# Optimization experiments

Measured on AMD Instinct MI355X. Metric: run time of the kernel, lower is better.

## Reference

```python
import math
import jax, jax.numpy as jnp
from jax import lax

D_MODEL = 1024
BATCH = 16
SEQ = 2048
DEPTH = 2
DEC_BATCH = 8
DEC_SEQ = 2048

HY_WIDTH = D_MODEL // 2
HY_ORDER = 2
FILT_EMB = 33
FILT_BANDS = (FILT_EMB - 1) // 2
FILT_HIDDEN = 64
DECAY_TARGET = 1e-2
FAST_DECAY_PCT = 0.3
SLOW_DECAY_PCT = 1.5
N_DIR = 2
HEAD_DIM = 64
N_Q_HEADS = (D_MODEL // 2) // HEAD_DIM
N_KV_HEADS = 2
GQA_GROUP = N_Q_HEADS // N_KV_HEADS
WINDOW = 128
BLOCK = 128
ROPE_THETA = 10000.0
ATTN_WIDTH = N_Q_HEADS * HEAD_DIM
KV_WIDTH = N_KV_HEADS * HEAD_DIM
HY_COLS = (HY_ORDER + 1) * HY_WIDTH
IN_COLS = HY_COLS + ATTN_WIDTH + 2 * KV_WIDTH + 2 * D_MODEL
SPLITS = (HY_COLS, HY_COLS + ATTN_WIDTH, HY_COLS + ATTN_WIDTH + KV_WIDTH,
          HY_COLS + ATTN_WIDTH + 2 * KV_WIDTH, HY_COLS + ATTN_WIDTH + 2 * KV_WIDTH + D_MODEL)
PEER_HEADS = 8
N_KEYS = 128
N_EXPERTS = N_KEYS * N_KEYS
PEER_TOPK = 16
PEER_QDIM = 256
PEER_HALF = PEER_QDIM // 2
PEER_CHUNK = 128
EPS = 1e-6


def rmsnorm(x, gain):
    x32 = x.astype(jnp.float32)
    y = x32 * lax.rsqrt(jnp.mean(x32 * x32, axis=-1, keepdims=True) + EPS)
    return y.astype(x.dtype) * gain


def rope(x):
    L = x.shape[1]
    inv = ROPE_THETA ** (-jnp.arange(0, HEAD_DIM, 2, dtype=jnp.float32) / HEAD_DIM)
    ang = jnp.arange(L, dtype=jnp.float32)[:, None] * inv[None, :]
    cos = jnp.cos(ang)[None, :, None, :]
    sin = jnp.sin(ang)[None, :, None, :]
    x32 = x.astype(jnp.float32)
    x1, x2 = x32[..., :HEAD_DIM // 2], x32[..., HEAD_DIM // 2:]
    return jnp.concatenate([x1 * cos - x2 * sin, x2 * cos + x1 * sin], axis=-1).astype(x.dtype)


def implicit_filters(L, w1, b1, freq, w2, b2, w3):
    f32 = jnp.float32
    t = jnp.linspace(0.0, 1.0, L, dtype=f32)[:, None]
    w = 2.0 * math.pi * jnp.arange(L, dtype=f32)[:, None] / L
    bands = jnp.linspace(1e-4, FILT_BANDS - 1, FILT_BANDS, dtype=f32)[None, :]
    z = jnp.concatenate([t, jnp.cos(bands * w), -jnp.sin(bands * w)], axis=-1)
    fr = freq.astype(f32)
    a = jnp.sin(fr * (z @ w1.astype(f32) + b1.astype(f32)))
    a = jnp.sin(fr * (a @ w2.astype(f32) + b2.astype(f32)))
    hf = (a @ w3.astype(f32)).reshape(L, HY_ORDER, N_DIR, HY_WIDTH)
    max_decay = math.log(DECAY_TARGET) / FAST_DECAY_PCT
    min_decay = math.log(DECAY_TARGET) / SLOW_DECAY_PCT
    deltas = jnp.linspace(min_decay, max_decay, HY_WIDTH, dtype=f32)
    hf = hf * jnp.exp(-t * jnp.abs(deltas))[:, None, None, :]
    h_full = jnp.concatenate([hf[:, :, 0], jnp.zeros((1, HY_ORDER, HY_WIDTH), f32), hf[:0:-1, :, 1]], axis=0)
    return jnp.fft.rfft(h_full, axis=0)


def fftconv(u, Hf, bias):
    L = u.shape[1]
    u32 = u.astype(jnp.float32)
    U = jnp.fft.rfft(u32, n=2 * L, axis=1)
    y = jnp.fft.irfft(U * Hf[None], n=2 * L, axis=1)[:, :L]
    return (y + u32 * bias.astype(jnp.float32)).astype(u.dtype)


def window_attention(q, k, v, sink):
    B, L = q.shape[0], q.shape[1]
    nb = L // BLOCK
    qb = q.reshape(B, nb, BLOCK, N_KV_HEADS, GQA_GROUP, HEAD_DIM)
    pad = ((0, 0), (BLOCK, BLOCK), (0, 0), (0, 0))
    kp = jnp.pad(k, pad).reshape(B, nb + 2, BLOCK, N_KV_HEADS, HEAD_DIM)
    vp = jnp.pad(v, pad).reshape(B, nb + 2, BLOCK, N_KV_HEADS, HEAD_DIM)
    kb = jnp.concatenate([kp[:, :-2], kp[:, 1:-1], kp[:, 2:]], axis=2)
    vb = jnp.concatenate([vp[:, :-2], vp[:, 1:-1], vp[:, 2:]], axis=2)
    s = jnp.einsum('bnqkgd,bnjkd->bnkgqj', qb, kb).astype(jnp.float32) * (HEAD_DIM ** -0.5)
    blk = jnp.arange(nb)[:, None, None] * BLOCK
    qpos = blk + jnp.arange(BLOCK)[None, :, None]
    kpos = blk - BLOCK + jnp.arange(3 * BLOCK)[None, None, :]
    valid = (jnp.abs(kpos - qpos) <= WINDOW) & (kpos >= 0) & (kpos < L)
    s = jnp.where(valid[None, :, None, None], s, -jnp.inf)
    sk = sink.astype(jnp.float32).reshape(N_KV_HEADS, GQA_GROUP)[None, None, :, :, None, None]
    m = jnp.maximum(jnp.max(s, axis=-1, keepdims=True), sk)
    p = jnp.exp(s - m)
    p = p / (jnp.sum(p, axis=-1, keepdims=True) + jnp.exp(sk - m))
    o = jnp.einsum('bnkgqj,bnjkd->bnqkgd', p.astype(v.dtype), vb)
    return o.reshape(B, L, ATTN_WIDTH)


def token_mixer(h, w_in, conv_w, conv_b, f_w1, f_b1, f_freq, f_w2, f_b2, f_w3, f_bias,
                q_gain, k_gain, sink, w_pa, w_pb, w_out):
    B, L, _ = h.shape
    z = h @ w_in
    hy, q, k, v, ga, gb = jnp.split(z, SPLITS, axis=-1)
    hp = jnp.pad(hy, ((0, 0), (1, 1), (0, 0)))
    hy = hp[:, :-2] * conv_w[0] + hp[:, 1:-1] * conv_w[1] + hp[:, 2:] * conv_w[2] + conv_b
    v0, x1, x2 = jnp.split(hy, HY_ORDER + 1, axis=-1)
    Hf = implicit_filters(L, f_w1, f_b1, f_freq, f_w2, f_b2, f_w3)
    zz = x1 * fftconv(v0, Hf[:, 0], f_bias[0])
    ya = x2 * fftconv(zz, Hf[:, 1], f_bias[1])
    q = rope(rmsnorm(q.reshape(B, L, N_Q_HEADS, HEAD_DIM), q_gain))
    k = rope(rmsnorm(k.reshape(B, L, N_KV_HEADS, HEAD_DIM), k_gain))
    v = v.reshape(B, L, N_KV_HEADS, HEAD_DIM)
    yb = window_attention(q, k, v, sink)
    merged = jax.nn.sigmoid(ga) * (ya @ w_pa) + jax.nn.sigmoid(gb) * (yb @ w_pb)
    return merged @ w_out


def peer(h, wq, k1, k2, u_tab, v_tab):
    B, L, D = h.shape
    T = B * L
    ht = h.reshape(T, D)
    q = (ht @ wq).reshape(T, PEER_HEADS, PEER_QDIM)
    s1 = jnp.einsum('thd,nd->thn', q[..., :PEER_HALF], k1).astype(jnp.float32)
    s2 = jnp.einsum('thd,nd->thn', q[..., PEER_HALF:], k2).astype(jnp.float32)
    v1, i1 = lax.top_k(s1, PEER_TOPK)
    v2, i2 = lax.top_k(s2, PEER_TOPK)
    cand = (v1[..., :, None] + v2[..., None, :]).reshape(T, PEER_HEADS, PEER_TOPK * PEER_TOPK)
    vs, ic = lax.top_k(cand, PEER_TOPK)
    e1 = jnp.take_along_axis(i1, ic // PEER_TOPK, axis=-1)
    e2 = jnp.take_along_axis(i2, ic % PEER_TOPK, axis=-1)
    idx = e1 * N_KEYS + e2
    g = jax.nn.softmax(vs, axis=-1).astype(h.dtype)
    nc = T // PEER_CHUNK

    def chunk(args):
        xc, ec, gc = args
        a = jnp.einsum('td,thkd->thk', xc, u_tab[ec])
        w = gc * jax.nn.gelu(a, approximate=False)
        return jnp.einsum('thk,thkd->td', w, v_tab[ec])

    y = lax.map(chunk, (ht.reshape(nc, PEER_CHUNK, D),
                        idx.reshape(nc, PEER_CHUNK, PEER_HEADS, PEER_TOPK),
                        g.reshape(nc, PEER_CHUNK, PEER_HEADS, PEER_TOPK)))
    return y.reshape(B, L, D)


def trunk(x, c, w_mod, b_mod, g_norm1, g_norm2, w_in, conv_w, conv_b, f_w1, f_b1, f_freq, f_w2, f_b2, f_w3,
          f_bias, q_gain, k_gain, sink, w_pa, w_pb, w_out, peer_wq, peer_k1, peer_k2, peer_u, peer_v):
    for l in range(DEPTH):
        mod = jax.nn.silu(c) @ w_mod[l] + b_mod[l]
        sh1, sc1, gt1, sh2, sc2, gt2 = [m[:, None, :] for m in jnp.split(mod, 6, axis=-1)]
        h = rmsnorm(x, g_norm1[l]) * (1.0 + sc1) + sh1
        x = x + gt1 * token_mixer(h, w_in[l], conv_w[l], conv_b[l], f_w1[l], f_b1[l], f_freq[l], f_w2[l],
                                  f_b2[l], f_w3[l], f_bias[l], q_gain[l], k_gain[l], sink[l],
                                  w_pa[l], w_pb[l], w_out[l])
        h = rmsnorm(x, g_norm2[l]) * (1.0 + sc2) + sh2
        x = x + gt2 * peer(h, peer_wq[l], peer_k1[l], peer_k2[l], peer_u[l], peer_v[l])
    return x


def setup_inputs(seed: int = 0) -> dict:
    key = jax.random.key(seed)
    ks = iter(jax.random.split(key, 32))
    f32 = jnp.float32

    def nrm(shape, scale):
        return jax.random.normal(next(ks), shape, f32) * scale

    def gain(shape):
        return 1.0 + nrm(shape, 0.02)

    D = D_MODEL
    return {
        'x_prompt': nrm((BATCH, SEQ, D), 1.0),
        'x_sample': nrm((DEC_BATCH, DEC_SEQ, D), 1.0),
        'c_prompt': nrm((BATCH, D), 1.0),
        'c_sample': nrm((DEC_BATCH, D), 1.0),
        'w_mod': nrm((DEPTH, D, 6 * D), 0.5 * D ** -0.5),
        'b_mod': nrm((DEPTH, 6 * D), 0.02),
        'g_norm1': gain((DEPTH, D)),
        'g_norm2': gain((DEPTH, D)),
        'w_in': nrm((DEPTH, D, IN_COLS), D ** -0.5),
        'conv_w': nrm((DEPTH, 3, HY_COLS), 3 ** -0.5),
        'conv_b': nrm((DEPTH, HY_COLS), 0.02),
        'f_w1': nrm((DEPTH, FILT_EMB, FILT_HIDDEN), FILT_EMB ** -0.5),
        'f_b1': nrm((DEPTH, FILT_HIDDEN), 0.02),
        'f_freq': gain((DEPTH, FILT_HIDDEN)),
        'f_w2': nrm((DEPTH, FILT_HIDDEN, FILT_HIDDEN), FILT_HIDDEN ** -0.5),
        'f_b2': nrm((DEPTH, FILT_HIDDEN), 0.02),
        'f_w3': nrm((DEPTH, FILT_HIDDEN, HY_ORDER * N_DIR * HY_WIDTH), 0.02),
        'f_bias': nrm((DEPTH, HY_ORDER, HY_WIDTH), 0.5),
        'q_gain': gain((DEPTH, HEAD_DIM)),
        'k_gain': gain((DEPTH, HEAD_DIM)),
        'sink': nrm((DEPTH, N_Q_HEADS), 0.5),
        'w_pa': nrm((DEPTH, HY_WIDTH, D), HY_WIDTH ** -0.5),
        'w_pb': nrm((DEPTH, ATTN_WIDTH, D), ATTN_WIDTH ** -0.5),
        'w_out': nrm((DEPTH, D, D), D ** -0.5),
        'peer_wq': nrm((DEPTH, D, PEER_HEADS * PEER_QDIM), D ** -0.5),
        'peer_k1': nrm((DEPTH, N_KEYS, PEER_HALF), PEER_HALF ** -0.5),
        'peer_k2': nrm((DEPTH, N_KEYS, PEER_HALF), PEER_HALF ** -0.5),
        'peer_u': nrm((DEPTH, N_EXPERTS, D), D ** -0.5),
        'peer_v': nrm((DEPTH, N_EXPERTS, D), PEER_HEADS ** -0.5),
    }


def reference(x_prompt, x_sample, c_prompt, c_sample, w_mod, b_mod, g_norm1, g_norm2, w_in, conv_w, conv_b,
              f_w1, f_b1, f_freq, f_w2, f_b2, f_w3, f_bias, q_gain, k_gain, sink, w_pa, w_pb, w_out,
              peer_wq, peer_k1, peer_k2, peer_u, peer_v):
    y_prompt = trunk(x_prompt, c_prompt, w_mod, b_mod, g_norm1, g_norm2, w_in, conv_w, conv_b, f_w1, f_b1,
                     f_freq, f_w2, f_b2, f_w3, f_bias, q_gain, k_gain, sink, w_pa, w_pb, w_out,
                     peer_wq, peer_k1, peer_k2, peer_u, peer_v)
    y_sample = trunk(x_sample, c_sample, w_mod, b_mod, g_norm1, g_norm2, w_in, conv_w, conv_b, f_w1, f_b1,
                     f_freq, f_w2, f_b2, f_w3, f_bias, q_gain, k_gain, sink, w_pa, w_pb, w_out,
                     peer_wq, peer_k1, peer_k2, peer_u, peer_v)
    return (y_prompt, y_sample)
```

## Files before the change

kernel.hip:

```cpp
#include <hip/hip_runtime.h>
#include <hip/hip_bf16.h>
#include <hip/hip_cooperative_groups.h>
#include <cstdio>
#include <cstdint>
namespace cg = cooperative_groups;

typedef unsigned short bf16_t;
using bf16x8 = __attribute__((ext_vector_type(8))) short;
using f32x16 = __attribute__((ext_vector_type(16))) float;

constexpr int DM = 1024;
constexpr int NB = 24;
constexpr int SEQ = 2048;
constexpr int NTOK = NB * SEQ;
constexpr int NBP = 16;
constexpr int INC = 4352;
constexpr int HYC = 1536;
constexpr int HYW = 512;
constexpr int QKVC = 768;
constexpr int TM = 192;
constexpr int NTILE = NTOK / TM;
constexpr int NTHR = 512;
constexpr int NEXP = 16384;
constexpr int SMEM_BYTES = 155648;
// ... 59 lines not shown
__device__ __forceinline__ void glds16(const bf16_t* g, char* l) {
  __builtin_amdgcn_global_load_lds((const __attribute__((address_space(1))) void*)g, (__attribute__((address_space(3))) void*)l, 16, 0, 0);
}
template <int NT>
__device__ __forceinline__ void gemm_core2(const bf16_t* __restrict__ A, int lda, const bf16_t* __restrict__ B, int ldb,
                                           int K, char* lds, f32x16 (&acc)[3][NT]) {
  constexpr int BROWS = 128 * NT;
  constexpr int STAGE = (192 + BROWS) * 128;
  const int tid = otid();
  const int lane = tid & 63, w = tid >> 6;
  const int wm = w >> 2, wn = w & 3;
#pragma unroll
  for (int i = 0; i < 3; ++i)
#pragma unroll
    for (int n = 0; n < NT; ++n)
#pragma unroll
      for (int j = 0; j < 16; ++j) acc[i][n][j] = 0.f;
  const int lr = lane >> 3, lc = lane & 7;
  const bf16_t* pa[3];
  const bf16_t* pb[2 * NT];
#pragma unroll
  for (int i = 0; i < 3; ++i) {
    const int row = (w + 8 * i) * 8 + lr;
    pa[i] = A + (size_t)row * lda + ((lc ^ ((row >> 1) & 7)) * 8);
  }
#pragma unroll
  for (int i = 0; i < 2 * NT; ++i) {
    const int row = (w + 8 * i) * 8 + lr;
    pb[i] = B + (size_t)row * ldb + ((lc ^ ((row >> 1) & 7)) * 8);
  }
  const int nk = K >> 6;
  lds_barrier();
  {
#pragma unroll
    for (int i = 0; i < 3; ++i) glds16(pa[i], lds + (w + 8 * i) * 1024);
#pragma unroll
    for (int i = 0; i < 2 * NT; ++i) glds16(pb[i], lds + 192 * 128 + (w + 8 * i) * 1024);
  }
  asm volatile("s_waitcnt vmcnt(0)" ::: "memory");
  __syncthreads();
  const int fr = lane & 31, hh = lane >> 5;
  int aoff[3], akey[3], boff[NT], bkey[NT];
#pragma unroll
  for (int mi = 0; mi < 3; ++mi) { const int r = wm * 96 + mi * 32 + fr; aoff[mi] = r * 128; akey[mi] = (r >> 1) & 7; }
#pragma unroll
  for (int ni = 0; ni < NT; ++ni) { const int r = wn * 32 * NT + ni * 32 + fr; boff[ni] = 192 * 128 + r * 128; bkey[ni] = (r >> 1) & 7; }
#pragma unroll 1
  for (int kt = 0; kt < nk; ++kt) {
    if (kt + 1 < nk) {
      char* sb = lds + ((kt + 1) & 1) * STAGE;
      const int ko = (kt + 1) << 6;
#pragma unroll
      for (int i = 0; i < 3; ++i) glds16(pa[i] + ko, sb + (w + 8 * i) * 1024);
#pragma unroll
      for (int i = 0; i < 2 * NT; ++i) glds16(pb[i] + ko, sb + 192 * 128 + (w + 8 * i) * 1024);
    }
    const char* st = lds + (kt & 1) * STAGE;
    bf16x8 afr[2][3], bfr[2][NT];
#pragma unroll
    for (int ni = 0; ni < NT; ++ni) bfr[0][ni] = *(const bf16x8*)(st + boff[ni] + ((hh ^ bkey[ni]) << 4));
#pragma unroll
    for (int mi = 0; mi < 3; ++mi) afr[0][mi] = *(const bf16x8*)(st + aoff[mi] + ((hh ^ akey[mi]) << 4));
#pragma unroll
    for (int kk = 0; kk < 4; ++kk) {
      const int cur = kk & 1, nxt = cur ^ 1;
      if (kk < 3) {
        const int kc = 2 * (kk + 1) + hh;
#pragma unroll
        for (int ni = 0; ni < NT; ++ni) bfr[nxt][ni] = *(const bf16x8*)(st + boff[ni] + ((kc ^ bkey[ni]) << 4));
#pragma unroll
        for (int mi = 0; mi < 3; ++mi) afr[nxt][mi] = *(const bf16x8*)(st + aoff[mi] + ((kc ^ akey[mi]) << 4));
      }
      __builtin_amdgcn_sched_barrier(0);
#pragma unroll
      for (int mi = 0; mi < 3; ++mi)
#pragma unroll
        for (int ni = 0; ni < NT; ++ni) acc[mi][ni] = __builtin_amdgcn_mfma_f32_32x32x16_bf16(afr[cur][mi], bfr[cur][ni], acc[mi][ni], 0, 0, 0);
      __builtin_amdgcn_sched_barrier(0);
    }
    asm volatile("s_waitcnt vmcnt(0)" ::: "memory");
    __syncthreads();
  }
}
template <int MODE>
__device__ __forceinline__ void gemm_f1(const bf16_t* __restrict__ A0, const bf16_t* __restrict__ A1, int lda,
                                        const bf16_t* __restrict__ B0, const bf16_t* __restrict__ B1, int ldb,
                                        char* lds, f32x16 (&acc)[3][2]) {
  constexpr int STAGE = (192 + 256) * 128;
  const int tid = otid();
  const int lane = tid & 63, w = tid >> 6;
  const int wm = w >> 2, wn = w & 3;
#pragma unroll
  for (int i = 0; i < 3; ++i)
#pragma unroll
    for (int n = 0; n < 2; ++n)
#pragma unroll
      for (int j = 0; j < 16; ++j) acc[i][n][j] = 0.f;
  const int lr = lane >> 3, lc = lane & 7;
  const bool hi = (w >= 4);
  int aofs[3];
  const bf16_t* pb[4];
#pragma unroll
  for (int i = 0; i < 3; ++i) {
    const int row = (w + 8 * i) * 8 + lr;
    aofs[i] = row * lda + ((lc ^ ((row >> 1) & 7)) * 8);
  }
#pragma unroll
  for (int i = 0; i < 4; ++i) {
    const int rb = (w + 8 * i) * 8 + lr;
    const int srow = i * 32 + (w & 3) * 8 + lr;
    pb[i] = (hi ? B1 : B0) + (size_t)srow * ldb + ((lc ^ ((rb >> 1) & 7)) * 8);
  }
  constexpr int NK = 16;
  auto issue = [&](int kt) {
    char* sb = lds + (kt & 1) * STAGE;
    const bf16_t* Ab = (MODE == 2 && kt >= 8) ? A1 : A0;
    const int ka = (MODE == 2) ? ((kt & 7) << 6) : (kt << 6);
#pragma unroll
    for (int i = 0; i < 3; ++i) glds16(Ab + aofs[i] + ka, sb + (w + 8 * i) * 1024);
    if (MODE == 1 || ((kt >= 8) == hi)) {
#pragma unroll
      for (int i = 0; i < 4; ++i) glds16(pb[i] + ka, sb + 192 * 128 + (w + 8 * i) * 1024);
    }
  };
  lds_barrier();
  issue(0);
  asm volatile("s_waitcnt vmcnt(0)" ::: "memory");
  __syncthreads();
  const int fr = lane & 31, hh = lane >> 5;
  int aoff[3], akey[3], boff[2], bkey[2];
#pragma unroll
  for (int mi = 0; mi < 3; ++mi) { const int r = wm * 96 + mi * 32 + fr; aoff[mi] = r * 128; akey[mi] = (r >> 1) & 7; }
#pragma unroll
  for (int ni = 0; ni < 2; ++ni) { const int r = wn * 64 + ni * 32 + fr; boff[ni] = 192 * 128 + r * 128; bkey[ni] = (r >> 1) & 7; }
#pragma unroll
  for (int hf = 0; hf < 2; ++hf) {
#pragma unroll 1
    for (int kt = hf * 8; kt < hf * 8 + 8; ++kt) {
      if (kt + 1 < NK) issue(kt + 1);
      const char* st = lds + (kt & 1) * STAGE;
#pragma unroll
      for (int kk = 0; kk < 4; ++kk) {
        const int kc = 2 * kk + hh;
        bf16x8 bfr[2];
#pragma unroll
        for (int ni = 0; ni < 2; ++ni) if (MODE == 1 || ni == hf) bfr[ni] = *(const bf16x8*)(st + boff[ni] + ((kc ^ bkey[ni]) << 4));
#pragma unroll
        for (int mi = 0; mi < 3; ++mi) {
          const bf16x8 afr = *(const bf16x8*)(st + aoff[mi] + ((kc ^ akey[mi]) << 4));
#pragma unroll
          for (int ni = 0; ni < 2; ++ni)
            if (MODE == 1 || ni == hf) acc[mi][ni] = __builtin_amdgcn_mfma_f32_32x32x16_bf16(afr, bfr[ni], acc[mi][ni], 0, 0, 0);
        }
      }
      asm volatile("s_waitcnt vmcnt(0)" ::: "memory");
      __syncthreads();
    }
  }
}

#define ACC_ROW(wm, mi, reg, lane) ((wm) * 96 + (mi) * 32 + ((reg) & 3) + 8 * ((reg) >> 2) + 4 * ((lane) >> 5))

template <int NT>
__device__ __forceinline__ void acc_to_lds(const f32x16 (&acc)[3][NT], float* ct, int LD, int half) {
  const int tid_ = otid(); const int lane = tid_ & 63, w = tid_ >> 6, wm = w >> 2, wn = w & 3;
  if (NT == 2 && (wn >> 1) != half) return;
#pragma unroll
  for (int ni = 0; ni < NT; ++ni) {
    const int n = (NT == 2 ? (wn & 1) * 64 : wn * 32) + ni * 32 + (lane & 31);
#pragma unroll
    for (int mi = 0; mi < 3; ++mi)
#pragma unroll
      for (int r = 0; r < 16; ++r) ct[ACC_ROW(wm, mi, r, lane) * LD + n] = acc[mi][ni][r];
  }
}
constexpr int LDT = 196;
template <int NT>
__device__ __forceinline__ void acc_to_lds_T(const f32x16 (&acc)[3][NT], float* ctT, int half) {
  const int tid_ = otid(); const int lane = tid_ & 63, w = tid_ >> 6, wm = w >> 2, wn = w & 3;
  if (NT == 2 && (wn >> 1) != half) return;
#pragma unroll
  for (int ni = 0; ni < NT; ++ni) {
    const int n = (NT == 2 ? (wn & 1) * 64 : wn * 32) + ni * 32 + (lane & 31);
#pragma unroll
    for (int mi = 0; mi < 3; ++mi)
#pragma unroll
      for (int g4 = 0; g4 < 4; ++g4) {
        const int r0 = wm * 96 + mi * 32 + 8 * g4 + 4 * (lane >> 5);
        float4 v; v.x = acc[mi][ni][g4 * 4 + 0]; v.y = acc[mi][ni][g4 * 4 + 1]; v.z = acc[mi][ni][g4 * 4 + 2]; v.w = acc[mi][ni][g4 * 4 + 3];
        *(float4*)(ctT + n * LDT + r0) = v;
      }
  }
}
__device__ __forceinline__ void store_tile_bf16(const float* ct, bf16_t* dst, int ldd, int tok0, int n0) {
#pragma unroll 1
  for (int it = otid(); it < 192 * 16; it += NTHR) {
    const int c8 = it & 15, r = it >> 4;
    const float4 a = *(const float4*)(ct + r * 132 + c8 * 8), b = *(const float4*)(ct + r * 132 + c8 * 8 + 4);
    uint4 o; o.x = pack2(a.x, a.y); o.y = pack2(a.z, a.w); o.z = pack2(b.x, b.y); o.w = pack2(b.z, b.w);
    *(uint4*)(dst + (size_t)(tok0 + r) * ldd + n0 + c8 * 8) = o;
  }
}

__device__ void p0_transpose_tile(const float* __restrict__ src, bf16_t* __restrict__ dst, int R, int C, int tr, int tc, char* smem) {
  float* t = (float*)smem;
  const int tid = otid();
  __syncthreads();
#pragma unroll
  for (int i = 0; i < 8; ++i) {
    int r = (tid >> 6) + 8 * i, c = tid & 63;
    t[r * 65 + c] = src[(size_t)(tr * 64 + r) * C + tc * 64 + c];
  }
  __syncthreads();
#pragma unroll
  for (int i = 0; i < 8; ++i) {
    int cc = (tid >> 6) + 8 * i, rr = tid & 63;
    dst[(size_t)(tc * 64 + cc) * R + tr * 64 + rr] = f2bf(t[rr * 65 + cc]);
  }
}

__device__ void p0_wc_item(const Params& p, int l, int ph, int kt, char* smem) {
  float* wqs = (float*)smem;
  float* ks = wqs + 64 * 129;
  const int tid = otid();
  const float* wq = p.peer_wq + (size_t)l * DM * 2048;
  const float* kk = ((ph & 1) ? p.peer_k2 : p.peer_k1) + (size_t)l * 128 * 128;
  __syncthreads();
  for (int e = tid; e < 64 * 128; e += NTHR) {
    int r = e >> 7, d = e & 127;
    wqs[r * 129 + d] = wq[(size_t)(kt * 64 + r) * 2048 + ph * 128 + d];
  }
  for (int e = tid; e < 128 * 128; e += NTHR) {
// ... 218 lines not shown
      float ss = 0.f;
#pragma unroll
      for (int i = 0; i < 4; ++i) ss += v[q][i].x * v[q][i].x + v[q][i].y * v[q][i].y + v[q][i].z * v[q][i].z + v[q][i].w * v[q][i].w;
      ss = wave_sum(ss);
      const float rs = rsqrtf(ss * (1.f / DM) + 1e-6f);
#pragma unroll
      for (int i = 0; i < 4; ++i) {
        const int j = lane * 4 + 256 * i;
        const float4 sc4 = *(const float4*)(scl + bi * 1024 + j);
        const float4 sh4 = *(const float4*)(shf + bi * 1024 + j);
        uint2 o;
        o.x = pack2(v[q][i].x * rs * sc4.x + sh4.x, v[q][i].y * rs * sc4.y + sh4.y);
        o.y = pack2(v[q][i].z * rs * sc4.z + sh4.z, v[q][i].w * rs * sc4.w + sh4.w);
        *(uint2*)(p.hbuf + (size_t)tok * DM + j) = o;
      }
    }
  }
  __syncthreads();
}

__device__ void phase_c(const Params& p, int tile, int l, bool from_inputs, char* smem) {
  norm_rows(p, tile, l, 0, from_inputs, smem);
  const int tid = otid();
  const int tok0 = tile * TM;
  const bf16_t* A = p.hbuf + (size_t)tok0 * DM;
  const bf16_t* W = p.WinT + (size_t)l * INC * DM;
  float* ct = (float*)smem;
  f32x16 acc[3][2];
#pragma unroll 1
  for (int nt = 0; nt < 9; ++nt) {
    gemm_core2<2>(A, DM, W + (size_t)nt * 256 * DM, DM, DM, smem, acc);
#pragma unroll 1
    for (int half = 0; half < 2; ++half) {
      const int nc = nt * 2 + half;
      if (nc < 12) {
        acc_to_lds_T<2>(acc, ct, half);
        lds_barrier();
#pragma unroll 1
        for (int it = tid; it < 128 * 24; it += NTHR) {
          const int tg = it % 24, nl = it / 24;
          const float4 a = *(const float4*)(ct + nl * LDT + tg * 8), b4 = *(const float4*)(ct + nl * LDT + tg * 8 + 4);
          uint4 o; o.x = pack2(a.x, a.y); o.y = pack2(a.z, a.w); o.z = pack2(b4.x, b4.y); o.w = pack2(b4.z, b4.w);
          const int tok = tok0 + tg * 8;
          const int b = tok >> 11, sq = tok & 2047;
          *(uint4*)(p.zT + ((size_t)b * HYC + nc * 128 + nl) * SEQ + sq) = o;
        }
      } else {
        acc_to_lds<2>(acc, ct, 132, half);
        lds_barrier();
        store_tile_bf16(ct, p.zqkv, QKVC, tok0, nc * 128 - HYC);
      }
      lds_barrier();
    }
  }
}

__device__ __forceinline__ void load_conv8(const bf16_t* __restrict__ zrow, int s0, float w0, float w1, float w2, float cb, float (&o)[8]) {
  uint4 v = *(const uint4*)(zrow + s0);
  float z[10];
  z[0] = (s0 > 0) ? bf2f(zrow[s0 - 1]) : 0.f;
  z[1] = lo2f(v.x); z[2] = hi2f(v.x); z[3] = lo2f(v.y); z[4] = hi2f(v.y);
  z[5] = lo2f(v.z); z[6] = hi2f(v.z); z[7] = lo2f(v.w); z[8] = hi2f(v.w);
  z[9] = (s0 + 8 < SEQ) ? bf2f(zrow[s0 + 8]) : 0.f;
#pragma unroll
  for (int i = 0; i < 8; ++i) o[i] = z[i] * w0 + z[i + 1] * w1 + z[i + 2] * w2 + cb;
}

struct Conv8In { uint4 v; unsigned short l, r; };
__device__ __forceinline__ void conv8_load(const bf16_t* __restrict__ zrow, int s0, Conv8In& c) {
  c.v = *(const uint4*)(zrow + s0);
  c.l = (s0 > 0) ? zrow[s0 - 1] : (unsigned short)0;
  c.r = (s0 + 8 < SEQ) ? zrow[s0 + 8] : (unsigned short)0;
}
__device__ __forceinline__ void conv8_eval(const Conv8In& c, float w0, float w1, float w2, float cb, float (&o)[8]) {
  float z[10];
  z[0] = bf2f(c.l);
  z[1] = lo2f(c.v.x); z[2] = hi2f(c.v.x); z[3] = lo2f(c.v.y); z[4] = hi2f(c.v.y);
  z[5] = lo2f(c.v.z); z[6] = hi2f(c.v.z); z[7] = lo2f(c.v.w); z[8] = hi2f(c.v.w);
  z[9] = bf2f(c.r);
#pragma unroll
  for (int i = 0; i < 8; ++i) o[i] = z[i] * w0 + z[i + 1] * w1 + z[i + 2] * w2 + cb;
}

typedef short s16x4 __attribute__((ext_vector_type(4)));
__device__ __forceinline__ s16x4 tr_read4(const bf16_t* lds_ptr) {
  return __builtin_amdgcn_ds_read_tr16_b64_v4i16((__attribute__((address_space(3))) s16x4*)(lds_ptr));
}

constexpr int HY_GS_ELEMS = 4112;
constexpr int HY_US_ROWS = 2072;
__device__ __forceinline__ void hyena_load_g(const Params& p, int l, int o, int c, bf16_t* Gs, int tid) {
  const bf16_t* g = p.Gf + ((size_t)((l * 2 + o) * 512 + c)) * 4096;
  *(uint4*)(Gs + 8 + tid * 8) = *(const uint4*)(g + tid * 8);
  if (tid == 0) { unsigned z = 0; asm volatile("" : "+v"(z)); const uint4 z4 = make_uint4(z, z, z, z); *(uint4*)Gs = z4; *(uint4*)(Gs + 4104) = z4; }
}

__device__ __forceinline__ void hyena_kloop(const bf16_t* Gs, const bf16_t* us, int rho, int lane, f32x16 (&acc)[8]) {
#pragma unroll
  for (int a = 0; a < 8; ++a)
#pragma unroll
    for (int j = 0; j < 16; ++j) acc[a][j] = 0.f;
  const int i = lane & 31, hh = lane >> 5;
  const bf16_t* ga = Gs + (2040 - 8 * i + 8 * hh) - 1792;
  const int l16 = lane & 15, q = l16 >> 2, pq = l16 & 3, g4 = lane >> 4;
  const bf16_t* ub = us + (rho + 8 * (g4 >> 1) + q) * 24 + 16 * (g4 & 1) + 4 * pq;
#pragma unroll 1
  for (int kap = 0; kap < 129; ++kap) {
    const s16x4 b0 = tr_read4(ub + kap * 384);
    const s16x4 b1 = tr_read4(ub + kap * 384 + 96);
    bf16x8 bfrag;
    bfrag[0] = b0[0]; bfrag[1] = b0[1]; bfrag[2] = b0[2]; bfrag[3] = b0[3];
    bfrag[4] = b1[0]; bfrag[5] = b1[1]; bfrag[6] = b1[2]; bfrag[7] = b1[3];
#pragma unroll
    for (int a = 0; a < 8; ++a) {
      const bf16x8 af = *(const bf16x8*)(ga + kap * 16 + 256 * (7 - a));
      acc[a] = __builtin_amdgcn_mfma_f32_32x32x16_bf16(af, bfrag, acc[a], 0, 0, 0);
    }
  }
}

__device__ __forceinline__ void hyena_acc_to_us(const f32x16 (&acc)[8], bf16_t* us, int rho, int lane) {
  const int n = lane & 31, hh = lane >> 5;
  if (n < 24) {
#pragma unroll
    for (int a = 0; a < 8; ++a)
#pragma unroll
      for (int r = 0; r < 16; ++r) {
        const int t = 256 * a + rho + 8 * ((r & 3) + 8 * (r >> 2) + 4 * hh);
        us[(t + 16) * 24 + n] = f2bf(acc[a][r]);
      }
  }
}

__device__ void hyena_item(const Params& p, int l, int c, char* smem) {
  bf16_t* Gs = (bf16_t*)smem;
  bf16_t* us = (bf16_t*)(smem + 8256);
  const int tid = otid();
  const int lane = tid & 63, w = tid >> 6;
  const float* cw = p.conv_w + (size_t)l * 3 * HYC;
  const float* cbp = p.conv_b + (size_t)l * HYC;
  __syncthreads();
  hyena_load_g(p, l, 0, c, Gs, tid);
  {
    unsigned z = 0; asm volatile("" : "+v"(z)); const uint4 z4 = make_uint4(z, z, z, z);
    if (tid < 48) *(uint4*)(us + tid * 8) = z4;
    else if (tid < 48 + 26) *(uint4*)(us + 2064 * 24 + (tid - 48) * 8) = z4;
  }
  {
    const float w0 = cw[c], w1 = cw[HYC + c], w2 = cw[2 * HYC + c], cb = cbp[c];
#pragma unroll 1
    for (int q0 = tid; q0 < 24 * 256; q0 += 4 * NTHR) {
      Conv8In cin[4];
#pragma unroll
      for (int j = 0; j < 4; ++j) {
        const int qq = q0 + j * NTHR;
        conv8_load(p.zT + ((size_t)(qq % 24) * HYC + c) * SEQ, (qq / 24) * 8, cin[j]);
      }
#pragma unroll
      for (int j = 0; j < 4; ++j) {
        const int qq = q0 + j * NTHR;
        const int b = qq % 24, s0 = (qq / 24) * 8;
        float v[8];
        conv8_eval(cin[j], w0, w1, w2, cb, v);
#pragma unroll
        for (int i = 0; i < 8; ++i) us[(s0 + i + 16) * 24 + b] = f2bf(v[i]);
      }
    }
  }
  __syncthreads();
  f32x16 acc[8];
// ... 183 lines not shown
#pragma unroll
        for (int j = 0; j < 8; ++j) pf[nt][s2][j] = (short)f2bf(S[8 * s2 + j]);
    }
#pragma unroll
    for (int dm = 0; dm < 2; ++dm)
#pragma unroll
      for (int s2 = 0; s2 < 2; ++s2) {
        const bf16_t* vp = vbase + (32 * kt + 16 * s2) * VS + 32 * dm;
        const s16x4 v0 = tr_read4(vp);
        const s16x4 v1 = tr_read4(vp + 8 * VS);
        bf16x8 vf;
        vf[0] = v0[0]; vf[1] = v0[1]; vf[2] = v0[2]; vf[3] = v0[3];
        vf[4] = v1[0]; vf[5] = v1[1]; vf[6] = v1[2]; vf[7] = v1[3];
#pragma unroll
        for (int nt = 0; nt < 2; ++nt) O[dm][nt] = __builtin_amdgcn_mfma_f32_32x32x16_bf16(vf, pf[nt][s2], O[dm][nt], 0, 0, 0);
      }
  }
#pragma unroll
  for (int nt = 0; nt < 2; ++nt) {
    const float ltot = lsum[nt] + __shfl_xor(lsum[nt], 32, 64);
    const float inv = 1.f / ltot;
    const int qpos = Q0 + 32 * nt + n;
    bf16_t* yo = p.yb + ((size_t)(b * SEQ + qpos)) * 512 + head * 64;
#pragma unroll
    for (int dm = 0; dm < 2; ++dm)
#pragma unroll
      for (int g = 0; g < 4; ++g) {
        uint2 o;
        o.x = pack2(O[dm][nt][4 * g + 0] * inv, O[dm][nt][4 * g + 1] * inv);
        o.y = pack2(O[dm][nt][4 * g + 2] * inv, O[dm][nt][4 * g + 3] * inv);
        *(uint2*)(yo + 32 * dm + 8 * g + 4 * hh) = o;
      }
  }
}

typedef float f32x2 __attribute__((ext_vector_type(2)));
__device__ void table_item(const Params& p, int l, int it) {
  const int tid = otid();
  const int lane = tid & 63, w = tid >> 6;
  const int which = it >> 9, r0 = (it & 511) * 32 + w * 4;
  const float* src = (which ? p.peer_v : p.peer_u) + (size_t)l * NEXP * DM;
  unsigned char* dst = which ? p.tabV8 : p.tabU8;
  float* sc = which ? p.sclV : p.sclU;
  float4 v[4][4];
#pragma unroll
  for (int rr = 0; rr < 4; ++rr)
#pragma unroll
    for (int i = 0; i < 4; ++i) v[rr][i] = *(const float4*)(src + (size_t)(r0 + rr) * DM + lane * 4 + 256 * i);
#pragma unroll
  for (int rr = 0; rr < 4; ++rr) {
    const int e = r0 + rr;
    float mx = 0.f;
#pragma unroll
    for (int i = 0; i < 4; ++i)
      mx = fmaxf(mx, fmaxf(fmaxf(fabsf(v[rr][i].x), fabsf(v[rr][i].y)), fmaxf(fabsf(v[rr][i].z), fabsf(v[rr][i].w))));
#pragma unroll
    for (int m = 32; m >= 1; m >>= 1) mx = fmaxf(mx, __shfl_xor(mx, m, 64));
    const float scale = (mx > 0.f) ? 440.f / mx : 1.f;
#pragma unroll
    for (int i = 0; i < 4; ++i) {
      int pk = __builtin_amdgcn_cvt_pk_fp8_f32(v[rr][i].x * scale, v[rr][i].y * scale, 0, false);
      pk = __builtin_amdgcn_cvt_pk_fp8_f32(v[rr][i].z * scale, v[rr][i].w * scale, pk, true);
      const int x = 2 * i + (lane >> 5);
      *(int*)(dst + ((size_t)x * NEXP + e) * 128 + (lane & 31) * 4) = pk;
    }
    if (lane == 0) sc[e] = (mx > 0.f) ? mx * (1.f / 440.f) : 1.f;
  }
}

constexpr int DE_N_HY = 512, DE_N_AT = 768, DE_N_TB = 1024;
__device__ void phase_de(const Params& p, int l, char* smem) {
  const int total = DE_N_HY + DE_N_AT + DE_N_TB + (l == 0 ? P0B_TOTAL : 0);
  for (int it = next_item(p.wq + 100 + l, smem); it < total; it = next_item(p.wq + 100 + l, smem)) {
    if (it < DE_N_HY) hyena_item(p, l, it, smem);
    else if (it < DE_N_HY + DE_N_AT) attn_item(p, l, it - DE_N_HY, smem);
    else if (it < DE_N_HY + DE_N_AT + DE_N_TB) table_item(p, l, it - DE_N_HY - DE_N_AT);
    else p0b_item(p, it - DE_N_HY - DE_N_AT - DE_N_TB, smem);
  }
}

__device__ void phase_f(const Params& p, int tile, int l, bool from_inputs, char* smem) {
  const int tid = otid();
  const int tok0 = tile * TM;
#pragma unroll 4
  for (int e = tid; e < TM * 64; e += NTHR) {
    const int r = e % TM, cg8 = e / TM;
    const int tok = tok0 + r, b = tok >> 11, sq = tok & 2047;
    const bf16_t* src = p.yaT + ((size_t)b * HYW + cg8 * 8) * SEQ + sq;
    uint4 o;
    o.x = (unsigned)src[0] | ((unsigned)src[SEQ] << 16);
    o.y = (unsigned)src[2 * SEQ] | ((unsigned)src[3 * SEQ] << 16);
    o.z = (unsigned)src[4 * SEQ] | ((unsigned)src[5 * SEQ] << 16);
    o.w = (unsigned)src[6 * SEQ] | ((unsigned)src[7 * SEQ] << 16);
    *(uint4*)(p.yatok + (size_t)tok * HYW + cg8 * 8) = o;
  }
  __syncthreads();
  const bf16_t* Ah = p.hbuf + (size_t)tok0 * DM;
  const bf16_t* Aya = p.yatok + (size_t)tok0 * HYW;
  const bf16_t* Ayb = p.yb + (size_t)tok0 * HYW;
  const bf16_t* Win = p.WinT + (size_t)l * INC * DM;
  const bf16_t* Wpa = p.WpaT + (size_t)l * DM * HYW;
  const bf16_t* Wpb = p.WpbT + (size_t)l * DM * HYW;
  float* ct = (float*)smem;
  f32x16 acc[3][2];
  unsigned sgp[3][2][8];
#pragma unroll 1
  for (int nc = 0; nc < 8; ++nc) {
    gemm_f1<1>(Ah, Ah, DM, Win + (size_t)(2304 + nc * 128) * DM, Win + (size_t)(3328 + nc * 128) * DM, DM, smem, acc);
#pragma unroll
    for (int mi = 0; mi < 3; ++mi)
#pragma unroll
      for (int ni = 0; ni < 2; ++ni)
#pragma unroll
        for (int q = 0; q < 8; ++q)
          sgp[mi][ni][q] = pack2(__builtin_amdgcn_rcpf(1.f + __expf(-acc[mi][ni][2 * q])), __builtin_amdgcn_rcpf(1.f + __expf(-acc[mi][ni][2 * q + 1])));
    gemm_f1<2>(Aya, Ayb, HYW, Wpa + (size_t)(nc * 128) * HYW, Wpb + (size_t)(nc * 128) * HYW, HYW, smem, acc);
    {
      const int tid_ = otid(); const int lane = tid_ & 63, w = tid_ >> 6, wm = w >> 2, wn = w & 3;
      const int n = wn * 32 + (lane & 31);
#pragma unroll
      for (int mi = 0; mi < 3; ++mi)
#pragma unroll
        for (int q = 0; q < 8; ++q) {
          const float m0 = lo2f(sgp[mi][0][q]) * acc[mi][0][2 * q] + lo2f(sgp[mi][1][q]) * acc[mi][1][2 * q];
          const float m1 = hi2f(sgp[mi][0][q]) * acc[mi][0][2 * q + 1] + hi2f(sgp[mi][1][q]) * acc[mi][1][2 * q + 1];
          ct[ACC_ROW(wm, mi, 2 * q, lane) * 132 + n] = m0;
          ct[ACC_ROW(wm, mi, 2 * q + 1, lane) * 132 + n] = m1;
        }
    }
    lds_barrier();
    store_tile_bf16(ct, p.merged, DM, tok0, nc * 128);
  }
  __syncthreads();
  const bf16_t* Am = p.merged + (size_t)tok0 * DM;
  const bf16_t* Wo = p.WoutT + (size_t)l * DM * DM;
  f32x16 acc2[3][2];
#pragma unroll 1
  for (int nt = 0; nt < 4; ++nt) {
    gemm_core2<2>(Am, DM, Wo + (size_t)(nt * 256) * DM, DM, DM, smem, acc2);
#pragma unroll 1
    for (int half = 0; half < 2; ++half) {
      acc_to_lds<2>(acc2, ct, 132, half);
      lds_barrier();
#pragma unroll 4
      for (int it = tid; it < 192 * 32; it += NTHR) {
        const int c4 = it & 31, r = it >> 5;
        const int tok = tok0 + r, b = tok >> 11;
        const int n = nt * 256 + half * 128 + c4 * 4;
        const float4 a = *(const float4*)(ct + r * 132 + c4 * 4);
        const float4 gt = *(const float4*)(p.mod + ((size_t)l * NB + b) * 6144 + 2048 + n);
        const float* xs = from_inputs ? xrow_in(p, tok) : (p.out + (size_t)tok * DM);
        float4 xo = *(const float4*)(xs + n);
        xo.x += gt.x * a.x; xo.y += gt.y * a.y; xo.z += gt.z * a.z; xo.w += gt.w * a.w;
        *(float4*)(p.out + (size_t)tok * DM + n) = xo;
      }
      lds_barrier();
    }
  }
  __syncthreads();
}

__device__ __forceinline__ void sort16_desc(float (&v)[16]) {
#pragma unroll
  for (int k = 2; k <= 16; k <<= 1)
#pragma unroll
    for (int j = k >> 1; j >= 1; j >>= 1)
#pragma unroll
      for (int i = 0; i < 16; ++i) {
        const int l = i ^ j;
        if (l > i) {
          const float hi = fmaxf(v[i], v[l]), lo = fminf(v[i], v[l]);
          if ((i & k) == 0) { v[i] = hi; v[l] = lo; } else { v[i] = lo; v[l] = hi; }
        }
      }
}
__device__ __forceinline__ void merge16_desc(float (&top)[16], const float (&g)[16]) {
#pragma unroll
  for (int i = 0; i < 16; ++i) top[i] = fmaxf(top[i], g[15 - i]);
#pragma unroll
  for (int j = 8; j >= 1; j >>= 1)
#pragma unroll
    for (int i = 0; i < 16; ++i) {
      const int l = i ^ j;
      if (l > i) { const float hi = fmaxf(top[i], top[l]), lo = fminf(top[i], top[l]); top[i] = hi; top[l] = lo; }
    }
}
__device__ __forceinline__ void topk_insert(float (&key)[16], float kx) {
#pragma unroll
  for (int i = 0; i < 16; ++i) {
    const float hi = fmaxf(key[i], kx);
    kx = fminf(key[i], kx);
    key[i] = hi;
  }
}

__device__ void phase_g(const Params& p, int tile, int l, char* smem) {
  norm_rows(p, tile, l, 1, false, smem);
  const int tid = otid();
  const int tok0 = tile * TM;
// ... 431 lines not shown
```

Before: 6.317 ms.

## Read transposed Hyena output directly in merge GEMM via LDS transpose reads

Removes the per-tile gather that transposed yaT (channel-major) into a token-major yatok buffer. The MODE 2 GEMM now loads the first K-half straight from yaT into LDS with a swizzled layout and builds the A fragments with ds_read_tr16_b64 transpose reads. This drops a global write and re-read plus a barrier per tile. The cost is more complex addressing and 16-byte global loads spread along the sequence dimension.

Measured after the change: 6.252 ms. No clear change (-1.0%).

```diff
diff --git a/kernel.hip b/kernel.hip
--- a/kernel.hip
+++ b/kernel.hip
@@ -165,10 +165,15 @@
     __syncthreads();
   }
 }
+typedef short s16x4 __attribute__((ext_vector_type(4)));
+__device__ __forceinline__ s16x4 tr_read4(const bf16_t* lds_ptr) {
+  return __builtin_amdgcn_ds_read_tr16_b64_v4i16((__attribute__((address_space(3))) s16x4*)(lds_ptr));
+}
+
 template <int MODE>
 __device__ __forceinline__ void gemm_f1(const bf16_t* __restrict__ A0, const bf16_t* __restrict__ A1, int lda,
                                         const bf16_t* __restrict__ B0, const bf16_t* __restrict__ B1, int ldb,
-                                        char* lds, f32x16 (&acc)[3][2]) {
+                                        char* lds, f32x16 (&acc)[3][2], int tok0 = 0) {
   constexpr int STAGE = (192 + 256) * 128;
   const int tid = otid();
   const int lane = tid & 63, w = tid >> 6;
@@ -195,12 +200,28 @@
     pb[i] = (hi ? B1 : B0) + (size_t)srow * ldb + ((lc ^ ((rb >> 1) & 7)) * 8);
   }
   constexpr int NK = 16;
+  int tofs[3];
+  if (MODE == 2) {
+#pragma unroll
+    for (int i = 0; i < 3; ++i) {
+      const int q = (w + 8 * i) * 64 + lane;
+      const int k = q / 24, pos = q - k * 24;
+      const int cch = pos ^ (((k >> 1) & 1) << 2);
+      const int tok = tok0 + cch * 8;
+      tofs[i] = (((tok >> 11) * HYW + k) * SEQ) + (tok & 2047);
+    }
+  }
   auto issue = [&](int kt) {
     char* sb = lds + (kt & 1) * STAGE;
-    const bf16_t* Ab = (MODE == 2 && kt >= 8) ? A1 : A0;
     const int ka = (MODE == 2) ? ((kt & 7) << 6) : (kt << 6);
-#pragma unroll
-    for (int i = 0; i < 3; ++i) glds16(Ab + aofs[i] + ka, sb + (w + 8 * i) * 1024);
+    if (MODE == 2 && kt < 8) {
+#pragma unroll
+      for (int i = 0; i < 3; ++i) glds16(A0 + tofs[i] + (size_t)ka * SEQ, sb + (w + 8 * i) * 1024);
+    } else {
+      const bf16_t* Ab = (MODE == 2) ? A1 : A0;
+#pragma unroll
+      for (int i = 0; i < 3; ++i) glds16(Ab + aofs[i] + ka, sb + (w + 8 * i) * 1024);
+    }
     if (MODE == 1 || ((kt >= 8) == hi)) {
 #pragma unroll
       for (int i = 0; i < 4; ++i) glds16(pb[i] + ka, sb + 192 * 128 + (w + 8 * i) * 1024);
@@ -216,6 +237,16 @@
   for (int mi = 0; mi < 3; ++mi) { const int r = wm * 96 + mi * 32 + fr; aoff[mi] = r * 128; akey[mi] = (r >> 1) & 7; }
 #pragma unroll
   for (int ni = 0; ni < 2; ++ni) { const int r = wn * 64 + ni * 32 + fr; boff[ni] = 192 * 128 + r * 128; bkey[ni] = (r >> 1) & 7; }
+  int toff[3];
+  if (MODE == 2) {
+    const int g4 = lane >> 4, tq = (lane & 15) >> 2, tp = lane & 3;
+    const int fk = ((tq >> 1) & 1) << 2;
+#pragma unroll
+    for (int mi = 0; mi < 3; ++mi) {
+      const int chunk = wm * 12 + mi * 4 + 2 * (g4 & 1) + (tp >> 1);
+      toff[mi] = (8 * (g4 >> 1) + tq) * 384 + ((chunk ^ fk) << 4) + (tp & 1) * 8;
+    }
+  }
 #pragma unroll
   for (int hf = 0; hf < 2; ++hf) {
 #pragma unroll 1
@@ -230,7 +261,15 @@
         for (int ni = 0; ni < 2; ++ni) if (MODE == 1 || ni == hf) bfr[ni] = *(const bf16x8*)(st + boff[ni] + ((kc ^ bkey[ni]) << 4));
 #pragma unroll
         for (int mi = 0; mi < 3; ++mi) {
-          const bf16x8 afr = *(const bf16x8*)(st + aoff[mi] + ((kc ^ akey[mi]) << 4));
+          bf16x8 afr;
+          if (MODE == 2 && hf == 0) {
+            const s16x4 t0 = tr_read4((const bf16_t*)(st + toff[mi] + kk * 6144));
+            const s16x4 t1 = tr_read4((const bf16_t*)(st + toff[mi] + kk * 6144 + 1536));
+            afr[0] = t0[0]; afr[1] = t0[1]; afr[2] = t0[2]; afr[3] = t0[3];
+            afr[4] = t1[0]; afr[5] = t1[1]; afr[6] = t1[2]; afr[7] = t1[3];
+          } else {
+            afr = *(const bf16x8*)(st + aoff[mi] + ((kc ^ akey[mi]) << 4));
+          }
 #pragma unroll
           for (int ni = 0; ni < 2; ++ni)
             if (MODE == 1 || ni == hf) acc[mi][ni] = __builtin_amdgcn_mfma_f32_32x32x16_bf16(afr, bfr[ni], acc[mi][ni], 0, 0, 0);
@@ -615,10 +654,6 @@
   for (int i = 0; i < 8; ++i) o[i] = z[i] * w0 + z[i + 1] * w1 + z[i + 2] * w2 + cb;
 }
 
-typedef short s16x4 __attribute__((ext_vector_type(4)));
-__device__ __forceinline__ s16x4 tr_read4(const bf16_t* lds_ptr) {
-  return __builtin_amdgcn_ds_read_tr16_b64_v4i16((__attribute__((address_space(3))) s16x4*)(lds_ptr));
-}
 
 constexpr int HY_GS_ELEMS = 4112;
 constexpr int HY_US_ROWS = 2072;
@@ -968,21 +1003,7 @@
 __device__ void phase_f(const Params& p, int tile, int l, bool from_inputs, char* smem) {
   const int tid = otid();
   const int tok0 = tile * TM;
-#pragma unroll 4
-  for (int e = tid; e < TM * 64; e += NTHR) {
-    const int r = e % TM, cg8 = e / TM;
-    const int tok = tok0 + r, b = tok >> 11, sq = tok & 2047;
-    const bf16_t* src = p.yaT + ((size_t)b * HYW + cg8 * 8) * SEQ + sq;
-    uint4 o;
-    o.x = (unsigned)src[0] | ((unsigned)src[SEQ] << 16);
-    o.y = (unsigned)src[2 * SEQ] | ((unsigned)src[3 * SEQ] << 16);
-    o.z = (unsigned)src[4 * SEQ] | ((unsigned)src[5 * SEQ] << 16);
-    o.w = (unsigned)src[6 * SEQ] | ((unsigned)src[7 * SEQ] << 16);
-    *(uint4*)(p.yatok + (size_t)tok * HYW + cg8 * 8) = o;
-  }
-  __syncthreads();
   const bf16_t* Ah = p.hbuf + (size_t)tok0 * DM;
-  const bf16_t* Aya = p.yatok + (size_t)tok0 * HYW;
   const bf16_t* Ayb = p.yb + (size_t)tok0 * HYW;
   const bf16_t* Win = p.WinT + (size_t)l * INC * DM;
   const bf16_t* Wpa = p.WpaT + (size_t)l * DM * HYW;
@@ -1000,7 +1021,7 @@
 #pragma unroll
         for (int q = 0; q < 8; ++q)
           sgp[mi][ni][q] = pack2(__builtin_amdgcn_rcpf(1.f + __expf(-acc[mi][ni][2 * q])), __builtin_amdgcn_rcpf(1.f + __expf(-acc[mi][ni][2 * q + 1])));
-    gemm_f1<2>(Aya, Ayb, HYW, Wpa + (size_t)(nc * 128) * HYW, Wpb + (size_t)(nc * 128) * HYW, HYW, smem, acc);
+    gemm_f1<2>(p.yaT, Ayb, HYW, Wpa + (size_t)(nc * 128) * HYW, Wpb + (size_t)(nc * 128) * HYW, HYW, smem, acc, tok0);
     {
       const int tid_ = otid(); const int lane = tid_ & 63, w = tid_ >> 6, wm = w >> 2, wn = w & 3;
       const int n = wn * 32 + (lane & 31);
```
